# Kernel tuning notes

Hardware: AMD Instinct MI355X
Metric: run time of the kernel (lower is better)

## Reference

```python
import math
import jax, jax.numpy as jnp
from jax import lax
import numpy as np

D_MODEL = 1024
BATCH = 8
SEQ = 8192
DEPTH = 2

CTX_LEN = 256
GRID_W = 64
EPS = 1e-6
ROPE_BASE = 10000.0
Q_BLOCK = 128
f32 = jnp.float32

H_A = 4
DH_A = 64
DV_A = 2 * DH_A
A_W = H_A * DV_A
H_B = 4
DH_B = 128
B_W = H_B * DH_B
GDN_CHUNK = 64
CONV_K = 5
H_C = 8
DH_C = 128
WIN_R = 8
WIN_C = 16
MIX_ODD = H_C * DH_C

MIX_EVEN = A_W + B_W
EVEN_IN = 3 * A_W + 4 * B_W + 4 * H_B
EVEN_CUTS = [A_W, 2 * A_W, 3 * A_W, 3 * A_W + 3 * B_W, 3 * A_W + 4 * B_W]
FF_HIDDEN = ((8 * D_MODEL // 3 + 255) // 256) * 256
N_EVEN = (DEPTH + 1) // 2
N_ODD = DEPTH // 2


def rms_norm(x, gain):
    xf = x.astype(f32)
    y = xf * lax.rsqrt(jnp.mean(xf * xf, axis=-1, keepdims=True) + EPS)
    return (y * gain.astype(f32)).astype(x.dtype)


def l2_norm(x):
    return x * lax.rsqrt(jnp.sum(x * x, axis=-1, keepdims=True) + EPS)


def heads(t, n):
    b, l, _ = t.shape
    return t.reshape(b, l, n, -1).transpose(0, 2, 1, 3)


def merge_heads(t):
    b, h, l, d = t.shape
    return t.transpose(0, 2, 1, 3).reshape(b, l, h * d)


def axial_rope(l, dim):
    n_freq = dim // 4
    inv = ROPE_BASE ** (-jnp.arange(n_freq, dtype=f32) / n_freq)
    t = jnp.arange(l)
    row = (t // GRID_W).astype(f32)
    col = (t % GRID_W).astype(f32)
    ang = jnp.concatenate([row[:, None] * inv, col[:, None] * inv], axis=-1)
    return jnp.cos(ang), jnp.sin(ang)


def apply_rope(x, cos, sin):
    xf = x.astype(f32).reshape(*x.shape[:-1], x.shape[-1] // 2, 2)
    x0, x1 = xf[..., 0], xf[..., 1]
    out = jnp.stack([x0 * cos - x1 * sin, x0 * sin + x1 * cos], axis=-1)
    return out.reshape(x.shape).astype(x.dtype)


def softmax_attention(q, k, v):
    s = jnp.einsum('bhqd,bhkd->bhqk', q, k).astype(f32) * (q.shape[-1] ** -0.5)
    return jnp.einsum('bhqk,bhkd->bhqd', jax.nn.softmax(s, axis=-1).astype(v.dtype), v)


def over_query_blocks(fn, qs):
    b, h, l, _ = qs[0].shape
    nb = l // Q_BLOCK
    blocked = tuple(jnp.moveaxis(t.reshape(b, h, nb, Q_BLOCK, t.shape[-1]), 2, 0) for t in qs)
    out = lax.map(lambda qq: fn(*qq), blocked)
    return jnp.moveaxis(out, 0, 2).reshape(b, h, l, out.shape[-1])


def diff_core(q1, q2, k1, k2, v, lam):
    scale = DH_A ** -0.5
    p1 = jax.nn.softmax(jnp.einsum('bhqd,bhkd->bhqk', q1, k1).astype(f32) * scale, axis=-1)
    p2 = jax.nn.softmax(jnp.einsum('bhqd,bhkd->bhqk', q2, k2).astype(f32) * scale, axis=-1)
    return jnp.einsum('bhqk,bhkd->bhqd', (p1 - lam * p2).astype(v.dtype), v)


def diff_attention(q, k, v, qc, kc, vc, qk_gain, lam_vec, subln, lam_init, cos, sin, ctx_out):
    lv = lam_vec.astype(f32)
    lam = jnp.exp(jnp.sum(lv[0] * lv[1])) - jnp.exp(jnp.sum(lv[2] * lv[3])) + lam_init

    def split_maps(t, gain, rope):
        t = heads(t, H_A)
        b, h, l, _ = t.shape
        t = rms_norm(t.reshape(b, h, l, 2, DH_A), gain)
        t1, t2 = t[..., 0, :], t[..., 1, :]
        if rope:
            t1, t2 = apply_rope(t1, cos, sin), apply_rope(t2, cos, sin)
        return t1, t2

    q1, q2 = split_maps(q, qk_gain[0], True)
    k1, k2 = split_maps(k, qk_gain[1], True)
    k1c, k2c = split_maps(kc, qk_gain[1], False)
    vh, vch = heads(v, H_A), heads(vc, H_A)
    k1a = jnp.concatenate([k1c, k1], axis=2)
    k2a = jnp.concatenate([k2c, k2], axis=2)
    va = jnp.concatenate([vch, vh], axis=2)
    o = over_query_blocks(lambda a, b_: diff_core(a, b_, k1a, k2a, va, lam), (q1, q2))

    def post(t):
        return merge_heads(rms_norm(t, subln) * (1.0 - lam_init))

    oc = None
    if ctx_out:
        q1c, q2c = split_maps(qc, qk_gain[0], False)
        oc = post(diff_core(q1c, q2c, k1c, k2c, vch, lam))
    return post(o), oc


def short_conv(t, w):
    c = t.shape[-1]
    y = lax.conv_general_dilated(t, w[:, None, :].astype(t.dtype), window_strides=(1,),
                                 padding=[(CONV_K // 2, CONV_K // 2)],
                                 dimension_numbers=('NWC', 'WIO', 'NWC'), feature_group_count=c)
    return jax.nn.silu(y)


def gdn_inputs(qkv, gates, conv_w, a_log, dt_bias):
    y = short_conv(qkv, conv_w).astype(f32)
    q, k, v = jnp.split(y, 3, axis=-1)
    q = l2_norm(heads(q, H_B)) * (DH_B ** -0.5)
    k = l2_norm(heads(k, H_B))
    v = heads(v, H_B)
    b, l, _ = gates.shape
    g = gates.astype(f32).transpose(0, 2, 1)
    beta = jax.nn.sigmoid(g[:, :2 * H_B]).reshape(b, 2, H_B, l)
    a = g[:, 2 * H_B:].reshape(b, 2, H_B, l)
    log_alpha = -jnp.exp(a_log.astype(f32))[None, :, :, None] * jax.nn.softplus(a + dt_bias.astype(f32)[None, :, :, None])
    return q, k, v, log_alpha, beta


def gated_delta_chunked(q, k, v, log_a, beta, s0):
    b, h, l, dk = q.shape
    dv = v.shape[-1]
    n = l // GDN_CHUNK
    rs = lambda t: t.reshape(b, h, n, GDN_CHUNK, *t.shape[3:])
    q, k, v, log_a, beta = rs(q), rs(k), rs(v), rs(log_a), rs(beta)
    g = jnp.cumsum(log_a, axis=-1)
    idx = jnp.arange(GDN_CHUNK)
    causal = idx[:, None] >= idx[None, :]
    strict = idx[:, None] > idx[None, :]
    decay = jnp.exp(jnp.where(causal, g[..., :, None] - g[..., None, :], -jnp.inf))
    kk = jnp.einsum('bhncd,bhnsd->bhncs', k, k)
    lmat = jnp.where(strict, beta[..., :, None] * decay * kk, 0.0)
    rhs = jnp.concatenate([beta[..., None] * v, (beta * jnp.exp(g))[..., None] * k], axis=-1)
    sol = lax.linalg.triangular_solve(jnp.eye(GDN_CHUNK, dtype=f32) + lmat, rhs,
                                      left_side=True, lower=True, unit_diagonal=True)
    u0, w = sol[..., :dv], sol[..., dv:]
    aqk = jnp.einsum('bhncd,bhnsd->bhncs', q, k) * decay
    qg = q * jnp.exp(g)[..., None]
    kg = k * jnp.exp(g[..., -1:] - g)[..., None]
    gl = jnp.exp(g[..., -1])

    def step(s, inp):
        u0_c, w_c, aqk_c, qg_c, kg_c, gl_c = inp
        u = u0_c - w_c @ s
        o = qg_c @ s + aqk_c @ u
        s = gl_c[..., None, None] * s + jnp.swapaxes(kg_c, -1, -2) @ u
        return s, o

    xs = tuple(jnp.moveaxis(t, 2, 0) for t in (u0, w, aqk, qg, kg, gl))
    s_fin, o = lax.scan(step, s0, xs)
    return jnp.moveaxis(o, 0, 2).reshape(b, h, l, dv), s_fin


def bidirectional_delta(lat, ctx):
    q, k, v, la, be = lat
    qc, kc, vc, lac, bec = ctx
    s0 = jnp.zeros((q.shape[0], H_B, DH_B, DH_B), f32)
    fl = lambda t: jnp.flip(t, axis=2)
    oc_f, s_f = gated_delta_chunked(qc, kc, vc, lac[:, 0], bec[:, 0], s0)
    oc_b, s_b = gated_delta_chunked(fl(qc), fl(kc), fl(vc), fl(lac[:, 1]), fl(bec[:, 1]), s0)
    o_f, _ = gated_delta_chunked(q, k, v, la[:, 0], be[:, 0], s_f)
    o_b, _ = gated_delta_chunked(fl(q), fl(k), fl(v), fl(la[:, 1]), fl(be[:, 1]), s_b)
    return o_f + fl(o_b), oc_f + fl(oc_b)


def gated_deltanet(qkv, gate, gates, qkv_c, gate_c, gates_c, conv_w, a_log, dt_bias, gain, ctx_out):
    lat = gdn_inputs(qkv, gates, conv_w, a_log, dt_bias)
    ctxi = gdn_inputs(qkv_c, gates_c, conv_w, a_log, dt_bias)
    o_lat, o_ctx = bidirectional_delta(lat, ctxi)

    def post(o, gg):
        b, l, _ = gg.shape
        o = rms_norm(o.transpose(0, 2, 1, 3), gain) * jax.nn.silu(gg.astype(f32).reshape(b, l, H_B, DH_B))
        return o.reshape(b, l, B_W).astype(gg.dtype)

    return post(o_lat, gate), (post(o_ctx, gate_c) if ctx_out else None)


def even_mixer(h, hc, w_in, w_out, qk_gain, lam_vec, subln, lam_init, conv_w, a_log, dt_bias,
               gdn_gain, cos, sin, ctx_out):
    qa, ka, va, qkv_b, g_b, gates_b = jnp.split(h @ w_in, EVEN_CUTS, axis=-1)
    qac, kac, vac, qkv_bc, g_bc, gates_bc = jnp.split(hc @ w_in, EVEN_CUTS, axis=-1)
    a_lat, a_ctx = diff_attention(qa, ka, va, qac, kac, vac, qk_gain, lam_vec, subln, lam_init,
                                  cos, sin, ctx_out)
    b_lat, b_ctx = gated_deltanet(qkv_b, g_b, gates_b, qkv_bc, g_bc, gates_bc, conv_w, a_log,
                                  dt_bias, gdn_gain, ctx_out)
    out = jnp.concatenate([a_lat, b_lat], axis=-1) @ w_out
    out_c = jnp.concatenate([a_ctx, b_ctx], axis=-1) @ w_out if ctx_out else None
    return out, out_c


def neighbourhood_attention(q, k, v, k_ctx, v_ctx, rpb):
    b, h, l, d = q.shape
    rows = l // GRID_W
    wr = min(WIN_R, rows)
    scale = d ** -0.5
    grid = lambda t: t.reshape(b, h, rows, GRID_W, d)
    qg, kg, vg = grid(q), grid(k), grid(v)
    cols = np.arange(GRID_W)
    c_start = np.clip(cols - WIN_C // 2, 0, GRID_W - WIN_C)
    col_mask = (cols[None, :] >= c_start[:, None]) & (cols[None, :] < c_start[:, None] + WIN_C)
    dc_idx = np.clip(cols[None, :] - cols[:, None] + WIN_C - 1, 0, 2 * WIN_C - 2)
    rpb_c = rpb[:, :, dc_idx]

    def row_block(r):
        r_start = jnp.clip(r - wr // 2, 0, rows - wr)
        q_r = lax.dynamic_index_in_dim(qg, r, axis=2, keepdims=False)
        k_b = lax.dynamic_slice_in_dim(kg, r_start, wr, axis=2)
        v_b = lax.dynamic_slice_in_dim(vg, r_start, wr, axis=2)
        dr_idx = r_start + jnp.arange(wr) - r + WIN_R - 1
        bias = jnp.take(rpb_c, dr_idx, axis=1).transpose(0, 2, 1, 3)
        s_lat = jnp.einsum('bhqd,bhrkd->bhqrk', q_r, k_b).astype(f32) * scale + bias.astype(f32)
        s_lat = jnp.where(col_mask[:, None, :], s_lat, -jnp.inf).reshape(b, h, GRID_W, wr * GRID_W)
        s_ctx = jnp.einsum('bhqd,bhkd->bhqk', q_r, k_ctx).astype(f32) * scale
        p = jax.nn.softmax(jnp.concatenate([s_lat, s_ctx], axis=-1), axis=-1).astype(v.dtype)
        p_lat = p[..., :wr * GRID_W].reshape(b, h, GRID_W, wr, GRID_W)
        return (jnp.einsum('bhqrk,bhrkd->bhqd', p_lat, v_b)
                + jnp.einsum('bhqk,bhkd->bhqd', p[..., wr * GRID_W:], v_ctx))

    out = lax.map(row_block, jnp.arange(rows))
    return jnp.moveaxis(out, 0, 2).reshape(b, h, l, d)


def odd_mixer(h, hc, w_in, w_out, qk_gain, rpb, ctx_out):
    q, k, v = jnp.split(h @ w_in, 3, axis=-1)
    kc, vc = jnp.split(hc @ w_in[:, MIX_ODD:], 2, axis=-1)
    q, k, v = rms_norm(heads(q, H_C), qk_gain[0]), rms_norm(heads(k, H_C), qk_gain[1]), heads(v, H_C)
    kc, vc = rms_norm(heads(kc, H_C), qk_gain[1]), heads(vc, H_C)
    out = merge_heads(neighbourhood_attention(q, k, v, kc, vc, rpb)) @ w_out
    out_c = None
    if ctx_out:
# ... rest of the reference not shown
```

## Files before the change

### kernel.hip

```cpp
#include <hip/hip_runtime.h>
#include <hip/hip_cooperative_groups.h>
#include <cstdio>
#include <cstdint>
namespace cg = cooperative_groups;

#define LAS __attribute__((address_space(3)))
typedef unsigned short bf16_t;
typedef short bf16x8 __attribute__((ext_vector_type(8)));
typedef short s16x4 __attribute__((ext_vector_type(4)));
typedef float f32x4 __attribute__((ext_vector_type(4)));
typedef float f32x16 __attribute__((ext_vector_type(16)));
typedef unsigned u32x4 __attribute__((ext_vector_type(4)));
typedef unsigned u32x2 __attribute__((ext_vector_type(2)));

#ifndef N_LAUNCH_MODE
#define N_LAUNCH_MODE 1
#endif

constexpr int DM = 1024, NLAT = 65536, NCTX = 2048, MTOT = NLAT + NCTX, SEQ = 8192, CTXL = 256, FF = 2816;
constexpr int EV_N = 3600, EV_NP = 3840, OD_N = 3072;
constexpr int NCHUNKP = 64 * 132;
constexpr int NTHREADS = 512;
constexpr int LDS_BYTES = 135168;

// ... 302 lines not shown
        const bool lat = row < NLAT;
        const float* src = lat ? xlat + (size_t)row * DM : xctx + (size_t)(row - NLAT) * DM;
        const float* mr = mod + (size_t)(lat ? (row >> 13) : 8) * 6144;
        f32x4 v[4]; float ss = 0.f;
#pragma unroll
        for (int i = 0; i < 4; ++i) { v[i] = *(const f32x4*)(src + lane * 4 + 256 * i); ss += v[i][0] * v[i][0] + v[i][1] * v[i][1] + v[i][2] * v[i][2] + v[i][3] * v[i][3]; }
#pragma unroll
        for (int o = 1; o < 64; o <<= 1) ss += __shfl_xor(ss, o);
        const float rstd = rsqrtf(ss * (1.f / 1024.f) + 1e-6f);
#pragma unroll
        for (int i = 0; i < 4; ++i) { const int c0 = lane * 4 + 256 * i;
            const f32x4 g = *(const f32x4*)(gain + c0), s1 = *(const f32x4*)(mr + scoff + c0), sh = *(const f32x4*)(mr + shoff + c0);
            float y[4];
#pragma unroll
            for (int j = 0; j < 4; ++j) y[j] = v[i][j] * rstd * g[j] * (1.f + s1[j]) + sh[j];
            u32x2 w; w.x = cvtpk(y[0], y[1]); w.y = cvtpk(y[2], y[3]);
            *(u32x2*)(h + (size_t)row * DM + c0) = w; }
    }
}

__device__ void prep0_phase(const Params& p) {
    const int lane = threadIdx.x & 63, wid = threadIdx.x >> 6;
    bf16_t* proj = (bf16_t*)(p.ws + WS_PROJ);
    bf16_t* qkvp = (bf16_t*)p.out;
    float* gbuf = (float*)(p.ws + WS_GATES);
    const int dsub = (lane & 7) * 8;
    const bool isrow = (lane & 7) < 4;
    float inv[4];
#pragma unroll
    for (int i = 0; i < 4; ++i) { const int pp = (lane & 7) * 4 + i; inv[i] = powf(10000.f, -(float)(pp & 15) / 16.f); }
    for (int row = blockIdx.x * 8 + wid; row < MTOT; row += gridDim.x * 8) {
        const bool lat = row < NLAT; const int t = lat ? (row & 8191) : ((row - NLAT) & 255); const int len = lat ? SEQ : CTXL;
        bf16_t* P = proj + (size_t)row * EV_NP;
        float cs[4], sn[4];
        if (lat) {
#pragma unroll
            for (int i = 0; i < 4; ++i) { const float ang = (isrow ? (float)(t >> 6) : (float)(t & 63)) * inv[i]; cs[i] = cosf(ang); sn[i] = sinf(ang); }
        } else {
#pragma unroll
            for (int i = 0; i < 4; ++i) { cs[i] = 1.f; sn[i] = 0.f; }
        }
#pragma unroll
        for (int which = 0; which < 2; ++which) {
            float v[8]; unpack8(*(const bf16x8*)(P + which * 512 + lane * 8), v);
            float ss = 0.f;
#pragma unroll
            for (int i = 0; i < 8; ++i) ss += v[i] * v[i];
            ss += __shfl_xor(ss, 1); ss += __shfl_xor(ss, 2); ss += __shfl_xor(ss, 4);
            const float rstd = rsqrtf(ss * (1.f / 64.f) + 1e-6f);
#pragma unroll
            for (int i = 0; i < 8; ++i) v[i] = v[i] * rstd * p.diff_qk_gain[which * 64 + dsub + i];
#pragma unroll
            for (int i = 0; i < 4; ++i) { const float x0 = v[2 * i], x1 = v[2 * i + 1]; v[2 * i] = x0 * cs[i] - x1 * sn[i]; v[2 * i + 1] = x0 * sn[i] + x1 * cs[i]; }
            if (which == 0) {
#pragma unroll
                for (int i = 0; i < 8; ++i) v[i] *= 0.125f * 1.4426950408889634f;
            }
            *(bf16x8*)(P + which * 512 + lane * 8) = pack8(v);
        }
#pragma unroll
        for (int i = 0; i < 3; ++i) {
            const int c0 = i * 512 + lane * 8;
            float y[8];
#pragma unroll
            for (int e = 0; e < 8; ++e) y[e] = 0.f;
#pragma unroll
            for (int j = 0; j < 5; ++j) { const int tt = t + j - 2;
                if (tt >= 0 && tt < len) { float xv[8]; unpack8(*(const bf16x8*)(proj + (size_t)(row + j - 2) * EV_NP + 1536 + c0), xv);
                    const f32x4 w0 = *(const f32x4*)(p.gdn_conv + j * 1536 + c0), w1 = *(const f32x4*)(p.gdn_conv + j * 1536 + c0 + 4);
#pragma unroll
                    for (int e = 0; e < 4; ++e) { y[e] += w0[e] * xv[e]; y[4 + e] += w1[e] * xv[4 + e]; } } }
#pragma unroll
            for (int e = 0; e < 8; ++e) y[e] = y[e] / (1.f + expf(-y[e]));
            if (i < 2) { float ss = 0.f;
#pragma unroll
                for (int e = 0; e < 8; ++e) ss += y[e] * y[e];
                ss += __shfl_xor(ss, 1); ss += __shfl_xor(ss, 2); ss += __shfl_xor(ss, 4); ss += __shfl_xor(ss, 8);
                const float s = rsqrtf(ss + 1e-6f) * (i == 0 ? 0.08838834764831845f : 1.f);
#pragma unroll
                for (int e = 0; e < 8; ++e) y[e] *= s; }
            *(bf16x8*)(qkvp + (size_t)row * 1536 + c0) = pack8(y);
        }
        if (lane < 16) { const float gv = bf2f(P[3584 + lane]); float o;
            if (lane < 8) o = 1.f / (1.f + expf(-gv));
            else { const float z = gv + p.gdn_dt_bias[lane - 8]; const float sp = z > 20.f ? z : log1pf(expf(z)); o = -expf(p.gdn_a_log[lane - 8]) * sp; }
            gbuf[(size_t)row * 16 + lane] = o; }
    }
}

__device__ __forceinline__ int gdn_row(int b, int pc, int tau, int dir) {
    const int tt = dir ? 63 - tau : tau;
    return pc < 4 ? NLAT + b * CTXL + pc * 64 + tt : b * SEQ + (pc - 4) * 64 + tt;
}
__device__ void gdn_pre_phase(const Params& p, unsigned char* lds) {
    const int lane = threadIdx.x & 63, wid = threadIdx.x >> 6;
    float* Lw = (float*)(lds + wid * 16896);
    float* gs = Lw + 4096; float* bs = gs + 64;
    const bf16_t* qkvp = (const bf16_t*)p.out;
    const float* gbuf = (const float*)(p.ws + WS_GATES);
    bf16_t* Tb = (bf16_t*)(p.ws + WS_T); bf16_t* Ab = (bf16_t*)(p.ws + WS_AQK);
    float* gv = (float*)(p.ws + WS_GV); float* bv = (float*)(p.ws + WS_BV);
    const int lane0 = lane;
    for (int cp = blockIdx.x * 8 + wid; cp < NCHUNKP; cp += gridDim.x * 8) {
        int lane = lane0; asm volatile("" : "+v"(lane));
        const int r32 = lane & 31, hi = lane >> 5;
        const int pc = cp % 132, ch = cp / 132, dir = ch & 1, h = (ch >> 1) & 3, b = ch >> 3;
        { const int R = gdn_row(b, pc, lane, dir);
          float g = gbuf[(size_t)R * 16 + 8 + dir * 4 + h]; const float be = gbuf[(size_t)R * 16 + dir * 4 + h];
#pragma unroll
          for (int o = 1; o < 64; o <<= 1) { const float t = __shfl_up(g, o); if (lane >= o) g += t; }
          gs[lane] = g; bs[lane] = be; gv[(size_t)cp * 64 + lane] = g; bv[(size_t)cp * 64 + lane] = be; }
        bf16x8 kf[2][8];
#pragma unroll
        for (int mi = 0; mi < 2; ++mi) { const size_t R = (size_t)gdn_row(b, pc, 32 * mi + r32, dir);
#pragma unroll
            for (int d0 = 0; d0 < 8; ++d0) kf[mi][d0] = *(const bf16x8*)(qkvp + R * 1536 + 512 + h * 128 + d0 * 16 + hi * 8); }
        bf16_t* Ao = Ab + (size_t)cp * 4096;
#pragma unroll
        for (int mi = 0; mi < 2; ++mi) {
            bf16x8 qf[8];
            { const size_t R = (size_t)gdn_row(b, pc, 32 * mi + r32, dir);
#pragma unroll
              for (int d0 = 0; d0 < 8; ++d0) qf[d0] = *(const bf16x8*)(qkvp + R * 1536 + h * 128 + d0 * 16 + hi * 8); }
#pragma unroll
            for (int ni = 0; ni <= mi; ++ni) {
                f32x16 ckk = {}, cqk = {};
#pragma unroll
                for (int d0 = 0; d0 < 8; ++d0) { ckk = __builtin_amdgcn_mfma_f32_32x32x16_bf16(kf[mi][d0], kf[ni][d0], ckk, 0, 0, 0);
                                                 cqk = __builtin_amdgcn_mfma_f32_32x32x16_bf16(qf[d0], kf[ni][d0], cqk, 0, 0, 0); }
                const int sg = 32 * ni + r32; const float gsg = gs[sg];
#pragma unroll
                for (int r = 0; r < 16; ++r) { const int tau = 32 * mi + crow(r, hi);
                    const float dec = tau >= sg ? expf(gs[tau] - gsg) : 0.f;
                    Lw[tau * 64 + sg] = tau > sg ? bs[tau] * dec * ckk[r] : 0.f;
                    Ao[tau * 64 + sg] = f2bf(cqk[r] * dec); }
                asm volatile("" ::: "memory");
            }
        }
#pragma unroll
        for (int r = 0; r < 16; ++r) Ao[crow(r, hi) * 64 + 32 + r32] = 0;
        float Tc[64];
#pragma unroll
        for (int i = 0; i < 64; ++i) { float a = (i == lane) ? 1.f : 0.f;
#pragma unroll
            for (int j = 0; j < i; ++j) a -= Lw[i * 64 + j] * Tc[j];
            Tc[i] = a; asm volatile("" ::: "memory"); }
        bf16_t* To = Tb + (size_t)cp * 4096;
#pragma unroll
        for (int i = 0; i < 64; ++i) To[i * 64 + lane] = f2bf(Tc[i]);
    }
}

constexpr int G_KA = 0, G_KV = 16384, G_QA = 32768, G_TT = 49152, G_AQ = G_TT + 9216, G_RT = G_AQ + 9216, G_UT = G_RT + 4608, G_UP = G_UT + 4608,
              G_ST = G_UP + 4608, G_VS = G_ST + 8704, G_GS = G_VS + 4096, G_BS = G_GS + 256, G_END = G_BS + 256;
__device__ void gdn_scan_phase(const Params& p, unsigned char* lds) {
    const int tid = threadIdx.x, lane = tid & 63, wid = tid >> 6, r32 = lane & 31, hi = lane >> 5;
    const bf16_t* qkvp = (const bf16_t*)p.out;
    const bf16_t* Tb = (const bf16_t*)(p.ws + WS_T); const bf16_t* Ab = (const bf16_t*)(p.ws + WS_AQK);
    const float* gv = (const float*)(p.ws + WS_GV); const float* bv = (const float*)(p.ws + WS_BV);
    bf16_t* obuf = (bf16_t*)(p.ws + WS_H);
    const float* gsl = (const float*)(lds + G_GS); const float* bsl = (const float*)(lds + G_BS);
    const int sr = tid >> 4, sc = (tid & 15) * 8;
    const int vb0 = (int)(uintptr_t)(lds + G_KV) + v_rd_base(lane);
    for (int wi = blockIdx.x; wi < 256; wi += gridDim.x) {
        const int chain = wi >> 2, cs = wi & 3, b = chain >> 3, h = (chain >> 1) & 3, dir = chain & 1;
        f32x16 Sacc = {};
        for (int i = tid; i < 8704 / 4; i += NTHREADS) ((unsigned*)(lds + G_ST))[i] = 0u;
        bf16x8 sk0, sk1, sq0, sq1, sT, sA, sV; float sg = 0.f;
#define GLOAD(step) do { const int pc_ = dir == 0 ? (step) : ((step) < 4 ? 3 - (step) : 4 + 127 - ((step) - 4)); \
        const size_t cp_ = (size_t)chain * 132 + pc_; \
        const size_t R0_ = (size_t)gdn_row(b, pc_, sr, dir), R1_ = (size_t)gdn_row(b, pc_, 32 + sr, dir); \
        sk0 = *(const bf16x8*)(qkvp + R0_ * 1536 + 512 + h * 128 + sc); sk1 = *(const bf16x8*)(qkvp + R1_ * 1536 + 512 + h * 128 + sc); \
        sq0 = *(const bf16x8*)(qkvp + R0_ * 1536 + h * 128 + sc); sq1 = *(const bf16x8*)(qkvp + R1_ * 1536 + h * 128 + sc); \
        sT = *(const bf16x8*)(Tb + cp_ * 4096 + tid * 8); sA = *(const bf16x8*)(Ab + cp_ * 4096 + tid * 8); \
        if (tid < 256) { const size_t Rv_ = (size_t)gdn_row(b, pc_, tid >> 2, dir); sV = *(const bf16x8*)(qkvp + Rv_ * 1536 + 1024 + h * 128 + cs * 32 + (tid & 3) * 8); } \
        if (tid < 64) sg = gv[cp_ * 64 + tid]; else if (tid < 128) sg = bv[cp_ * 64 + tid - 64]; } while (0)
#define GWRITE() do { *(bf16x8*)(lds + G_KA + KSWZ(sr, sc * 2)) = sk0; *(bf16x8*)(lds + G_KA + KSWZ(32 + sr, sc * 2)) = sk1; \
        *(bf16x8*)(lds + G_KV + v_st(sr, sc)) = sk0; *(bf16x8*)(lds + G_KV + v_st(32 + sr, sc)) = sk1; \
        *(bf16x8*)(lds + G_QA + KSWZ(sr, sc * 2)) = sq0; *(bf16x8*)(lds + G_QA + KSWZ(32 + sr, sc * 2)) = sq1; \
        *(bf16x8*)(lds + G_TT + (tid >> 3) * 144 + (tid & 7) * 16) = sT; *(bf16x8*)(lds + G_AQ + (tid >> 3) * 144 + (tid & 7) * 16) = sA; \
        if (tid < 256) *(bf16x8*)(lds + G_VS + (tid >> 2) * 64 + (tid & 3) * 16) = sV; \
        if (tid < 64) ((float*)(lds + G_GS))[tid] = sg; else if (tid < 128) ((float*)(lds + G_BS))[tid - 64] = sg; } while (0)
        GLOAD(0);
        for (int step = 0; step < 132; ++step) {
            GWRITE();
            __syncthreads();
            if (step + 1 < 132) GLOAD(step + 1);
            const int pc = dir == 0 ? step : (step < 4 ? 3 - step : 4 + 127 - (step - 4));
            f32x16 acc = {};
            const int mi = wid & 1;
            if (wid < 4) {
                const unsigned char* At = lds + (wid < 2 ? G_KA : G_QA);
#pragma unroll
                for (int d0 = 0; d0 < 8; ++d0) {
                    const bf16x8 a = *(const bf16x8*)(At + KSWZ(32 * mi + r32, (d0 * 16 + hi * 8) * 2));
                    const bf16x8 bb = *(const bf16x8*)(lds + G_ST + r32 * 272 + (d0 * 16 + hi * 8) * 2);
                    acc = __builtin_amdgcn_mfma_f32_32x32x16_bf16(a, bb, acc, 0, 0, 0); }
                if (wid < 2) {
#pragma unroll
                    for (int g4 = 0; g4 < 4; ++g4) { float rv[4];
#pragma unroll
                        for (int j = 0; j < 4; ++j) { const int tau = 32 * mi + 8 * g4 + 4 * hi + j;
                            const float vv = bf2f(*(const bf16_t*)(lds + G_VS + tau * 64 + r32 * 2));
                            rv[j] = bsl[tau] * (vv - expf(gsl[tau]) * acc[g4 * 4 + j]); }
                        u32x2 w; w.x = cvtpk(rv[0], rv[1]); w.y = cvtpk(rv[2], rv[3]);
                        *(u32x2*)(lds + G_RT + r32 * 144 + (32 * mi + 8 * g4 + 4 * hi) * 2) = w; }
                } else {
#pragma unroll
                    for (int r = 0; r < 16; ++r) acc[r] *= expf(gsl[32 * mi + crow(r, hi)]);
                }
            }
            __syncthreads();
            if (wid < 2) {
                f32x16 u = {};
#pragma unroll
                for (int s = 0; s < 4; ++s) {
                    const bf16x8 a = *(const bf16x8*)(lds + G_TT + (32 * mi + r32) * 144 + (16 * s + hi * 8) * 2);
                    const bf16x8 bb = *(const bf16x8*)(lds + G_RT + r32 * 144 + (16 * s + hi * 8) * 2);
                    u = __builtin_amdgcn_mfma_f32_32x32x16_bf16(a, bb, u, 0, 0, 0); }
                const float glast = gsl[63];
#pragma unroll
                for (int g4 = 0; g4 < 4; ++g4) { float uv[4], up[4];
#pragma unroll
                    for (int j = 0; j < 4; ++j) { const int tau = 32 * mi + 8 * g4 + 4 * hi + j; uv[j] = u[g4 * 4 + j]; up[j] = uv[j] * expf(glast - gsl[tau]); }
                    u32x2 w; w.x = cvtpk(uv[0], uv[1]); w.y = cvtpk(uv[2], uv[3]);
                    *(u32x2*)(lds + G_UT + r32 * 144 + (32 * mi + 8 * g4 + 4 * hi) * 2) = w;
                    u32x2 w2; w2.x = cvtpk(up[0], up[1]); w2.y = cvtpk(up[2], up[3]);
                    *(u32x2*)(lds + G_UP + r32 * 144 + (32 * mi + 8 * g4 + 4 * hi) * 2) = w2; }
            }
            __syncthreads();
            if (wid == 2 || wid == 3) {
#pragma unroll
                for (int s = 0; s < 4; ++s) {
                    const bf16x8 a = *(const bf16x8*)(lds + G_AQ + (32 * mi + r32) * 144 + (16 * s + hi * 8) * 2);
                    const bf16x8 bb = *(const bf16x8*)(lds + G_UT + r32 * 144 + (16 * s + hi * 8) * 2);
                    acc = __builtin_amdgcn_mfma_f32_32x32x16_bf16(a, bb, acc, 0, 0, 0); }
#pragma unroll
                for (int r = 0; r < 16; ++r) { const size_t R = (size_t)gdn_row(b, pc, 32 * mi + crow(r, hi), dir);
                    obuf[((size_t)dir * MTOT + R) * 512 + h * 128 + cs * 32 + r32] = f2bf(acc[r]); }
            } else if (wid >= 4) {
                const float gl = expf(gsl[63]);
#pragma unroll
                for (int r = 0; r < 16; ++r) Sacc[r] *= gl;
                const bf16x8 pa0 = *(const bf16x8*)(lds + G_UP + r32 * 144 + (0 + hi * 8) * 2), pa1 = *(const bf16x8*)(lds + G_UP + r32 * 144 + (16 + hi * 8) * 2),
                             pa2 = *(const bf16x8*)(lds + G_UP + r32 * 144 + (32 + hi * 8) * 2), pa3 = *(const bf16x8*)(lds + G_UP + r32 * 144 + (48 + hi * 8) * 2);
                const int d0 = wid - 4;
                if (d0 == 0) pv_one<0>(Sacc, vb0, pa0, pa1, pa2, pa3); else if (d0 == 1) pv_one<1>(Sacc, vb0, pa0, pa1, pa2, pa3);
                else if (d0 == 2) pv_one<2>(Sacc, vb0, pa0, pa1, pa2, pa3); else pv_one<3>(Sacc, vb0, pa0, pa1, pa2, pa3);
#pragma unroll
                for (int r = 0; r < 16; ++r) *(bf16_t*)(lds + G_ST + crow(r, hi) * 272 + (32 * d0 + r32) * 2) = f2bf(Sacc[r]);
            }
            __syncthreads();
        }
#undef GLOAD
#undef GWRITE
    }
}

__device__ void gdn_post_phase(const Params& p) {
    const int lane = threadIdx.x & 63, wid = threadIdx.x >> 6;
    const bf16_t* obuf = (const bf16_t*)(p.ws + WS_H);
    const bf16_t* proj = (const bf16_t*)(p.ws + WS_PROJ);
    bf16_t* mix = (bf16_t*)(p.ws + WS_MIX);
    const int d = (lane & 15) * 8;
    for (int row = blockIdx.x * 8 + wid; row < MTOT; row += gridDim.x * 8) {
        float a[8], bb[8], g[8], y[8];
        unpack8(*(const bf16x8*)(obuf + (size_t)row * 512 + lane * 8), a);
        unpack8(*(const bf16x8*)(obuf + ((size_t)MTOT + row) * 512 + lane * 8), bb);
        unpack8(*(const bf16x8*)(proj + (size_t)row * EV_NP + 3072 + lane * 8), g);
        float ss = 0.f;
#pragma unroll
        for (int i = 0; i < 8; ++i) { a[i] += bb[i]; ss += a[i] * a[i]; }
        ss += __shfl_xor(ss, 1); ss += __shfl_xor(ss, 2); ss += __shfl_xor(ss, 4); ss += __shfl_xor(ss, 8);
        const float rstd = rsqrtf(ss * (1.f / 128.f) + 1e-6f);
#pragma unroll
        for (int i = 0; i < 8; ++i) y[i] = a[i] * rstd * p.gdn_norm[d + i] * (g[i] / (1.f + expf(-g[i])));
        *(bf16x8*)(mix + (size_t)row * DM + 512 + lane * 8) = pack8(y);
    }
}

__device__ void diffattn_phase(const Params& p, unsigned char* lds) {
    const int tid = threadIdx.x, wid = tid >> 6, lane = tid & 63, r32 = lane & 31, hi = lane >> 5;
    const bf16_t* proj = (const bf16_t*)(p.ws + WS_PROJ);
    bf16_t* mix = (bf16_t*)(p.ws + WS_MIX);
    float gq = 0.f, gk = 0.f, s01 = 0.f, s23 = 0.f;
    for (int i = 0; i < 64; ++i) { gq = fmaxf(gq, fabsf(p.diff_qk_gain[i])); gk = fmaxf(gk, fabsf(p.diff_qk_gain[64 + i]));
        s01 += p.diff_lambda[i] * p.diff_lambda[64 + i]; s23 += p.diff_lambda[128 + i] * p.diff_lambda[192 + i]; }
    const float MC = 8.f * gq * gk * 1.4426950408889634f + 1.f;
    const float lam = expf(s01) - expf(s23) + 0.2f;
    unsigned char* Vl = lds; unsigned char* Kl = lds + 32768;
    float* X = (float*)(lds + 65536); float* li = (float*)(lds + 131072) + wid * 64;
    const int sr = tid >> 4, sc = (tid & 15) * 8, vst0 = v_st(sr, sc), vst1 = v_st(32 + sr, sc);
    const int vb0 = (int)(uintptr_t)Vl + v_rd_base(lane);
    const int map = wid >> 2, wq = wid & 3;
    for (int it = blockIdx.x; it < 2112; it += gridDim.x) {
        int b, h, NT, qrow0;
        if (it < 2048) { b = it >> 8; h = (it >> 6) & 3; const int qb = it & 63; NT = 132; qrow0 = b * SEQ + qb * 128; }
        else { const int j = it - 2048; b = j >> 3; h = (j >> 1) & 3; NT = 4; qrow0 = NLAT + b * CTXL + (j & 1) * 128; }
        bf16x8 qr[4];
        { const bf16_t* qp = proj + (size_t)(qrow0 + 32 * wq + r32) * EV_NP + h * 128 + map * 64 + hi * 8;
#pragma unroll
          for (int d0 = 0; d0 < 4; ++d0) qr[d0] = *(const bf16x8*)(qp + d0 * 16); }
        f32x16 o[4] = {}; float lsum = 0.f;
        bf16x8 vs0, vs1, ks0, ks1;
#define DLOAD(j) do { const size_t R0_ = (size_t)((j) < 4 ? NLAT + b * CTXL + 64 * (j) : b * SEQ + 64 * ((j) - 4)) + sr; \
        const bf16_t* pp_ = proj + R0_ * EV_NP + h * 128 + sc; \
        vs0 = *(const bf16x8*)(pp_ + 1024); vs1 = *(const bf16x8*)(pp_ + 1024 + (size_t)32 * EV_NP); \
        ks0 = *(const bf16x8*)(pp_ + 512); ks1 = *(const bf16x8*)(pp_ + 512 + (size_t)32 * EV_NP); } while (0)
#define DWRITE(bf) do { *(bf16x8*)(Vl + (bf) * 16384 + vst0) = vs0; *(bf16x8*)(Vl + (bf) * 16384 + vst1) = vs1; \
        *(bf16x8*)(Kl + (bf) * 16384 + KSWZ(sr, sc * 2)) = ks0; *(bf16x8*)(Kl + (bf) * 16384 + KSWZ(32 + sr, sc * 2)) = ks1; } while (0)
        DLOAD(0); DWRITE(0); __syncthreads();
        for (int j = 0; j < NT; ++j) {
            if (j + 1 < NT) DLOAD(j + 1);
            const int bf = j & 1;
            f32x16 p0 = {}, p1 = {};
            const unsigned char* Ks = Kl + bf * 16384;
#pragma unroll
            for (int d0 = 0; d0 < 4; ++d0) { const int cb = (map * 64 + d0 * 16 + hi * 8) * 2;
                const bf16x8 b0 = *(const bf16x8*)(Ks + KSWZ(r32, cb)), b1 = *(const bf16x8*)(Ks + KSWZ(32 + r32, cb));
                p0 = __builtin_amdgcn_mfma_f32_32x32x16_bf16(b0, qr[d0], p0, 0, 0, 0);
                p1 = __builtin_amdgcn_mfma_f32_32x32x16_bf16(b1, qr[d0], p1, 0, 0, 0); }
#pragma unroll
            for (int r = 0; r < 16; ++r) { p0[r] = __builtin_amdgcn_exp2f(p0[r] - MC); p1[r] = __builtin_amdgcn_exp2f(p1[r] - MC); lsum += p0[r] + p1[r]; }
            bf16x8 pa0, pa1, pa2, pa3;
            PK4(p0, 0, pa0); PK4(p0, 8, pa1); PK4(p1, 0, pa2); PK4(p1, 8, pa3);
            pv_d0(o, vb0 + bf * 16384, pa0, pa1, pa2, pa3);
            if (j + 1 < NT) DWRITE((j + 1) & 1);
            __syncthreads();
        }
#undef DLOAD
#undef DWRITE
        const float lt = halfswap_add(lsum);
        if (hi == 0) li[r32] = lt;
        asm volatile("s_waitcnt lgkmcnt(0)" ::: "memory");
        float rli[16];
#pragma unroll
        for (int r = 0; r < 16; ++r) rli[r] = 1.f / li[crow(r, hi)];
        if (map == 1) {
#pragma unroll
            for (int d0 = 0; d0 < 4; ++d0)
#pragma unroll
                for (int r = 0; r < 16; ++r) X[(wq * 64 + d0 * 16 + r) * 64 + lane] = o[d0][r] * rli[r] * lam;
        }
        __syncthreads();
        if (map == 0) {
#pragma unroll
            for (int d0 = 0; d0 < 4; ++d0)
#pragma unroll
                for (int r = 0; r < 16; ++r) o[d0][r] = o[d0][r] * rli[r] - X[(wq * 64 + d0 * 16 + r) * 64 + lane];
#pragma unroll
            for (int r = 0; r < 16; ++r) {
                float ss = o[0][r] * o[0][r] + o[1][r] * o[1][r] + o[2][r] * o[2][r] + o[3][r] * o[3][r];
                ss += __shfl_xor(ss, 1); ss += __shfl_xor(ss, 2); ss += __shfl_xor(ss, 4); ss += __shfl_xor(ss, 8); ss += __shfl_xor(ss, 16);
                const float rstd = rsqrtf(ss * (1.f / 128.f) + 1e-6f) * 0.8f;
                bf16_t* mp = mix + (size_t)(qrow0 + 32 * wq + crow(r, hi)) * DM + h * 128 + r32;
#pragma unroll
                for (int d0 = 0; d0 < 4; ++d0) mp[32 * d0] = f2bf(o[d0][r] * rstd * p.diff_subln[32 * d0 + r32]);
            }
        }
        __syncthreads();
    }
}

__device__ void natten_phase(const Params& p, unsigned char* lds) {
    const int tid = threadIdx.x, wid = tid >> 6, lane = tid & 63, r32 = lane & 31, hi = lane >> 5;
    const bf16_t* proj = (const bf16_t*)(p.ws + WS_PROJ);
    bf16_t* mix = (bf16_t*)(p.ws + WS_MIX);
    constexpr float L2E = 1.4426950408889634f;
    float gq = 0.f, gk = 0.f, rmax = 0.f;
    for (int i = 0; i < 128; ++i) { gq = fmaxf(gq, fabsf(p.na_qk_gain[i])); gk = fmaxf(gk, fabsf(p.na_qk_gain[128 + i])); }
    for (int i = 0; i < 8 * 15 * 31; ++i) rmax = fmaxf(rmax, fabsf(p.na_rpb[i]));
    const float MC = (11.313708499f * gq * gk + rmax) * L2E + 1.f;
    unsigned char* Vl = lds; unsigned char* Kl = lds + 32768;
    float* rpbs = (float*)(lds + 65536);
    float* li = (float*)(lds + 133120) + wid * 64;
    unsigned char* Qs = lds + 67584 + wid * 8192 + lane * 16;
    const int sr = tid >> 4, sc = (tid & 15) * 8, vst0 = v_st(sr, sc), vst1 = v_st(32 + sr, sc);
    const int vb0 = (int)(uintptr_t)Vl + v_rd_base(lane);
    const float* gkp = p.na_qk_gain + 128 + sc;
    for (int it = blockIdx.x; it < 2048; it += gridDim.x) {
        const int b = it >> 8, h = (it >> 5) & 7, rq = it & 31;
        const int grow = 4 * rq + (wid >> 1), qc = (wid & 1) * 32 + r32;
        const size_t qR = (size_t)b * SEQ + grow * 64 + qc;
        for (int i = tid; i < 465; i += NTHREADS) rpbs[i] = p.na_rpb[h * 465 + i] * L2E;
        { float ss = 0.f;
#pragma unroll
          for (int d0 = 0; d0 < 8; ++d0) { float qv[8]; unpack8(*(const bf16x8*)(proj + qR * OD_N + h * 128 + d0 * 16 + hi * 8), qv);
#pragma unroll
              for (int i = 0; i < 8; ++i) ss += qv[i] * qv[i]; }
          ss = halfswap_add(ss);
          const float rs = rsqrtf(ss * (1.f / 128.f) + 1e-6f) * 0.08838834764831845f * L2E;
#pragma unroll
          for (int d0 = 0; d0 < 8; ++d0) { float qv[8]; unpack8(*(const bf16x8*)(proj + qR * OD_N + h * 128 + d0 * 16 + hi * 8), qv);
#pragma unroll
              for (int i = 0; i < 8; ++i) qv[i] *= rs * p.na_qk_gain[d0 * 16 + hi * 8 + i];
              *(bf16x8*)(Qs + d0 * 1024) = pack8(qv); } }
        int lo = 4 * rq - 4; lo = lo < 0 ? 0 : (lo > 120 ? 120 : lo);
        int hi_r = 4 * rq + 3 - 4; hi_r = hi_r < 0 ? 0 : (hi_r > 120 ? 120 : hi_r); hi_r += 7;
        const int nlat = hi_r - lo + 1, NT = nlat + 4;
        int wsr = grow - 4; wsr = wsr < 0 ? 0 : (wsr > 120 ? 120 : wsr);
        int cst = qc - 8; cst = cst < 0 ? 0 : (cst > 48 ? 48 : cst);
        f32x16 o[4] = {}; float lsum = 0.f;
        bf16x8 vs0, vs1, ks0, ks1;
#define NLOAD(j) do { const size_t R0_ = (size_t)((j) < nlat ? b * SEQ + (lo + (j)) * 64 : NLAT + b * CTXL + 64 * ((j) - nlat)) + sr; \
        const bf16_t* pp_ = proj + R0_ * OD_N + h * 128 + sc; \
        vs0 = *(const bf16x8*)(pp_ + 2048); vs1 = *(const bf16x8*)(pp_ + 2048 + (size_t)32 * OD_N); \
        ks0 = *(const bf16x8*)(pp_ + 1024); ks1 = *(const bf16x8*)(pp_ + 1024 + (size_t)32 * OD_N); } while (0)
#define KNORM(kx) do { float f_[8]; unpack8(kx, f_); float ss_ = 0.f; _Pragma("unroll") for (int i_ = 0; i_ < 8; ++i_) ss_ += f_[i_] * f_[i_]; \
        ss_ += __shfl_xor(ss_, 1); ss_ += __shfl_xor(ss_, 2); ss_ += __shfl_xor(ss_, 4); ss_ += __shfl_xor(ss_, 8); \
        const float rs_ = rsqrtf(ss_ * (1.f / 128.f) + 1e-6f); _Pragma("unroll") for (int i_ = 0; i_ < 8; ++i_) f_[i_] *= rs_ * gkp[i_]; kx = pack8(f_); } while (0)
#define NWRITE(bf) do { KNORM(ks0); KNORM(ks1); *(bf16x8*)(Vl + (bf) * 16384 + vst0) = vs0; *(bf16x8*)(Vl + (bf) * 16384 + vst1) = vs1; \
        *(bf16x8*)(Kl + (bf) * 16384 + KSWZ(sr, sc * 2)) = ks0; *(bf16x8*)(Kl + (bf) * 16384 + KSWZ(32 + sr, sc * 2)) = ks1; } while (0)
        NLOAD(0); NWRITE(0); __syncthreads();
        for (int j = 0; j < NT; ++j) {
            if (j + 1 < NT) NLOAD(j + 1);
            const int bf = j & 1;
            const bool islat = j < nlat; const int kr = lo + j;
            const bool active = !islat || (kr >= wsr && kr <= wsr + 7);
            if (active) {
                f32x16 p0 = {}, p1 = {};
                const unsigned char* Ks = Kl + bf * 16384;
#pragma unroll
                for (int d0 = 0; d0 < 8; ++d0) { const int cb = (d0 * 16 + hi * 8) * 2;
                    const bf16x8 b0 = *(const bf16x8*)(Ks + KSWZ(r32, cb)), b1 = *(const bf16x8*)(Ks + KSWZ(32 + r32, cb));
                    const bf16x8 qd = *(const bf16x8*)(Qs + d0 * 1024);
                    p0 = __builtin_amdgcn_mfma_f32_32x32x16_bf16(b0, qd, p0, 0, 0, 0);
                    p1 = __builtin_amdgcn_mfma_f32_32x32x16_bf16(b1, qd, p1, 0, 0, 0); }
                if (islat) {
                    const float* rb = rpbs + (kr - grow + 7) * 31 + 15 - qc + 4 * hi;
                    const int mofs = 4 * hi - cst;
#pragma unroll
                    for (int r = 0; r < 16; ++r) {
                        const int kb = (r & 3) + 8 * (r >> 2);
                        const float e0 = __builtin_amdgcn_exp2f(p0[r] + rb[kb] - MC), e1 = __builtin_amdgcn_exp2f(p1[r] + rb[32 + kb] - MC);
                        p0[r] = ((unsigned)(kb + mofs) < 16u) ? e0 : 0.f; p1[r] = ((unsigned)(32 + kb + mofs) < 16u) ? e1 : 0.f;
                        lsum += p0[r] + p1[r]; }
                } else {
#pragma unroll
                    for (int r = 0; r < 16; ++r) { p0[r] = __builtin_amdgcn_exp2f(p0[r] - MC); p1[r] = __builtin_amdgcn_exp2f(p1[r] - MC); lsum += p0[r] + p1[r]; }
                }
                bf16x8 pa0, pa1, pa2, pa3;
                PK4(p0, 0, pa0); PK4(p0, 8, pa1); PK4(p1, 0, pa2); PK4(p1, 8, pa3);
                pv_d0(o, vb0 + bf * 16384, pa0, pa1, pa2, pa3);
            }
            if (j + 1 < NT) NWRITE((j + 1) & 1);
            __syncthreads();
        }
#undef NLOAD
#undef KNORM
#undef NWRITE
        const float lt = halfswap_add(lsum);
        if (hi == 0) li[r32] = lt;
        asm volatile("s_waitcnt lgkmcnt(0)" ::: "memory");
#pragma unroll
        for (int r = 0; r < 16; ++r) { const float rl = 1.f / li[crow(r, hi)];
            bf16_t* mp = mix + ((size_t)b * SEQ + grow * 64 + (wid & 1) * 32 + crow(r, hi)) * DM + h * 128 + r32;
#pragma unroll
            for (int d0 = 0; d0 < 4; ++d0) mp[32 * d0] = f2bf(o[d0][r] * rl); }
        __syncthreads();
    }
}

constexpr int NPH = 18;
__global__ void __launch_bounds__(NTHREADS, 2) fwd_megakernel(Params p) {
    extern __shared__ __attribute__((aligned(16))) unsigned char lds[];
    cg::grid_group grid = cg::this_grid();
    LAS unsigned char* ldsl = (LAS unsigned char*)lds;
    const int lo = p.ph_lo, hi = p.ph_hi;
#ifdef ONLY_PH
#define IN(k) (((ONLY_PH >> (k)) & 1) && lo <= (k) && (k) < hi)
#else
#define IN(k) (lo <= (k) && (k) < hi)
#endif
#define SEAM(k) do { if (IN(k) && IN((k) + 1)) grid.sync(); } while (0)
    unsigned char* ws = p.ws;
    const bf16_t* H = (const bf16_t*)(ws + WS_H);
    bf16_t* PROJ = (bf16_t*)(ws + WS_PROJ);
    const bf16_t* MIX = (const bf16_t*)(ws + WS_MIX);
    float* CTXRES = (float*)(ws + WS_CTXRES);
    const float* MOD = (const float*)(ws + WS_MOD);
    const int G = gridDim.x, c = blockIdx.x;

    if (IN(0)) { ada_phase(p, lds); wconv_phase(p, lds); }
    SEAM(0);
    if (IN(1)) norm_phase(p, p.x, p.ctx, 0, 0, MTOT);
    SEAM(1);
    if (IN(2)) { pg8::Gemm g{H, (const bf16_t*)(ws + WS_W_EVIN), MTOT, EV_NP, DM}; pg8::StaticOrder S; S.init(MTOT, EV_NP, G, c);
        pg8::EpiBf16 E{PROJ, EV_NP}; pg8::gemm_phase(ldsl, g, S, E); }
    SEAM(2);
    if (IN(3)) prep0_phase(p);
    SEAM(3);
    if (IN(4)) gdn_pre_phase(p, lds);
    SEAM(4);
    if (IN(5)) { gdn_scan_phase(p, lds); __syncthreads(); diffattn_phase(p, lds); }
    SEAM(5);
    if (IN(6)) gdn_post_phase(p);
    SEAM(6);
    if (IN(7)) { pg8::Gemm g{MIX, (const bf16_t*)(ws + WS_W_EVOUT), MTOT, DM, DM}; pg8::StaticOrder S; S.init(MTOT, DM, G, c);
        pg8::EpiResid E{p.x, p.ctx, p.out, CTXRES, MOD, 2048}; pg8::gemm_phase(ldsl, g, S, E); }
    SEAM(7);
    if (IN(8)) norm_phase(p, p.out, CTXRES, 0, 1, MTOT);
    SEAM(8);
    if (IN(9)) { pg8::Gemm g{H, (const bf16_t*)(ws + WS_W_FFIN), MTOT, 2 * FF, DM}; pg8::StaticOrder S; S.init(MTOT, 2 * FF, G, c);
        pg8::EpiSwiglu E{PROJ, FF}; pg8::gemm_phase(ldsl, g, S, E); }
    SEAM(9);
    if (IN(10)) { pg8::Gemm g{PROJ, (const bf16_t*)(ws + WS_W_FFOUT), MTOT, DM, FF}; pg8::StaticOrder S; S.init(MTOT, DM, G, c);
        pg8::EpiResid E{p.out, CTXRES, p.out, CTXRES, MOD, 5120}; pg8::gemm_phase(ldsl, g, S, E); }
    SEAM(10);
    if (IN(11)) norm_phase(p, p.out, CTXRES, 1, 0, MTOT);
    SEAM(11);
    if (IN(12)) { pg8::Gemm g{H, (const bf16_t*)(ws + WS_W_ODIN), MTOT, OD_N, DM}; pg8::StaticOrder S; S.init(MTOT, OD_N, G, c);
        pg8::EpiBf16 E{PROJ, OD_N}; pg8::gemm_phase(ldsl, g, S, E); }
    SEAM(12);
    if (IN(13)) natten_phase(p, lds);
    SEAM(13);
    if (IN(14)) { pg8::Gemm g{MIX, (const bf16_t*)(ws + WS_W_ODOUT), NLAT, DM, DM}; pg8::StaticOrder S; S.init(NLAT, DM, G, c);
        pg8::EpiResid E{p.out, CTXRES, p.out, CTXRES, MOD + 9 * 6144, 2048}; pg8::gemm_phase(ldsl, g, S, E); }
    SEAM(14);
    if (IN(15)) norm_phase(p, p.out, CTXRES, 1, 1, NLAT);
    SEAM(15);
    if (IN(16)) { pg8::Gemm g{H, (const bf16_t*)(ws + WS_W_FFIN) + (size_t)2 * FF * DM, NLAT, 2 * FF, DM}; pg8::StaticOrder S; S.init(NLAT, 2 * FF, G, c);
        pg8::EpiSwiglu E{PROJ, FF}; pg8::gemm_phase(ldsl, g, S, E); }
    SEAM(16);
    if (IN(17)) { pg8::Gemm g{PROJ, (const bf16_t*)(ws + WS_W_FFOUT) + (size_t)DM * FF, NLAT, DM, FF}; pg8::StaticOrder S; S.init(NLAT, DM, G, c);
        pg8::EpiResid E{p.out, CTXRES, p.out, CTXRES, MOD + 9 * 6144, 5120}; pg8::gemm_phase(ldsl, g, S, E); }
#undef IN
#undef SEAM
}

extern "C" void kernel_launch(void* const* d_in, const int* in_sizes, int n_in, void* d_out, int out_size, void* d_ws, size_t ws_size, hipStream_t stream) {
    static int grid = 0;
    if (grid == 0) {
        if (n_in != 23 || ws_size < WS_END) { fprintf(stderr, "kernel_launch: n_in %d ws %zu (need %zu)\n", n_in, ws_size, (size_t)WS_END); grid = -1; return; }
        int dev = 0, cus = 0, per_cu = 0;
        hipGetDevice(&dev); hipDeviceGetAttribute(&cus, hipDeviceAttributeMultiprocessorCount, dev);
        if (hipFuncSetAttribute((const void*)fwd_megakernel, hipFuncAttributeMaxDynamicSharedMemorySize, LDS_BYTES) != hipSuccess) { fprintf(stderr, "hipFuncSetAttribute failed\n"); grid = -1; return; }
        if (hipOccupancyMaxActiveBlocksPerMultiprocessor(&per_cu, (const void*)fwd_megakernel, NTHREADS, LDS_BYTES) != hipSuccess || per_cu < 1) per_cu = 1;
        (void)hipGetLastError();
        grid = cus * 1;
    }
    if (grid < 0) return;
    Params p{};
    const float** pp = (const float**)&p;
    for (int i = 0; i < 23; ++i) pp[i] = (const float*)d_in[i];
    p.out = (float*)d_out; p.ws = (unsigned char*)d_ws;
#if N_LAUNCH_MODE == 1
    p.ph_lo = 0; p.ph_hi = NPH;
    void* args[] = {&p};
    hipError_t e = hipLaunchCooperativeKernel((void*)fwd_megakernel, dim3(grid), dim3(NTHREADS), args, LDS_BYTES, stream);
    if (e != hipSuccess) fprintf(stderr, "cooperative launch failed: %s (grid %d)\n", hipGetErrorString(e), grid);
#else
    for (int k = 0; k < NPH; ++k) { p.ph_lo = k; p.ph_hi = k + 1;
        hipLaunchKernelGGL(fwd_megakernel, dim3(grid), dim3(NTHREADS), LDS_BYTES, stream, p); }
#endif
}
```

Measured before the change: 8.602 ms.

## Software-pipeline diff-attention QK/softmax, split GDN state into hi/lo bf16, drop max shift

The differential attention loop becomes a triple-buffered software pipeline: the QK MFMA for the next tile is issued while the softmax and PV of the previous tile run, and Q moves from registers into LDS. The GDN scan stores its state as a bf16 high part plus a bf16 residual and runs two MFMAs per step, which raises accuracy at the cost of extra LDS traffic and compute. The constant max-subtraction (MC) in both attention kernels is removed, saving the per-block gain scan but risking exp overflow on large logits.

```diff
diff --git a/kernel.hip b/kernel.hip
--- a/kernel.hip
+++ b/kernel.hip
@@ -478,7 +478,7 @@
 }
 
 constexpr int G_KA = 0, G_KV = 16384, G_QA = 32768, G_TT = 49152, G_AQ = G_TT + 9216, G_RT = G_AQ + 9216, G_UT = G_RT + 4608, G_UP = G_UT + 4608,
-              G_ST = G_UP + 4608, G_VS = G_ST + 8704, G_GS = G_VS + 4096, G_BS = G_GS + 256, G_END = G_BS + 256;
+              G_ST = G_UP + 4608, G_ST2 = G_ST + 8704, G_VS = G_ST2 + 8704, G_GS = G_VS + 4096, G_BS = G_GS + 256, G_END = G_BS + 256;
 __device__ void gdn_scan_phase(const Params& p, unsigned char* lds) {
     const int tid = threadIdx.x, lane = tid & 63, wid = tid >> 6, r32 = lane & 31, hi = lane >> 5;
     const bf16_t* qkvp = (const bf16_t*)p.out;
@@ -491,7 +491,7 @@
     for (int wi = blockIdx.x; wi < 256; wi += gridDim.x) {
         const int chain = wi >> 2, cs = wi & 3, b = chain >> 3, h = (chain >> 1) & 3, dir = chain & 1;
         f32x16 Sacc = {};
-        for (int i = tid; i < 8704 / 4; i += NTHREADS) ((unsigned*)(lds + G_ST))[i] = 0u;
+        for (int i = tid; i < 2 * 8704 / 4; i += NTHREADS) ((unsigned*)(lds + G_ST))[i] = 0u;
         bf16x8 sk0, sk1, sq0, sq1, sT, sA, sV; float sg = 0.f;
 #define GLOAD(step) do { const int pc_ = dir == 0 ? (step) : ((step) < 4 ? 3 - (step) : 4 + 127 - ((step) - 4)); \
         const size_t cp_ = (size_t)chain * 132 + pc_; \
@@ -521,7 +521,9 @@
                 for (int d0 = 0; d0 < 8; ++d0) {
                     const bf16x8 a = *(const bf16x8*)(At + KSWZ(32 * mi + r32, (d0 * 16 + hi * 8) * 2));
                     const bf16x8 bb = *(const bf16x8*)(lds + G_ST + r32 * 272 + (d0 * 16 + hi * 8) * 2);
-                    acc = __builtin_amdgcn_mfma_f32_32x32x16_bf16(a, bb, acc, 0, 0, 0); }
+                    const bf16x8 bl = *(const bf16x8*)(lds + G_ST2 + r32 * 272 + (d0 * 16 + hi * 8) * 2);
+                    acc = __builtin_amdgcn_mfma_f32_32x32x16_bf16(a, bb, acc, 0, 0, 0);
+                    acc = __builtin_amdgcn_mfma_f32_32x32x16_bf16(a, bl, acc, 0, 0, 0); }
                 if (wid < 2) {
 #pragma unroll
                     for (int g4 = 0; g4 < 4; ++g4) { float rv[4];
@@ -574,7 +576,9 @@
                 if (d0 == 0) pv_one<0>(Sacc, vb0, pa0, pa1, pa2, pa3); else if (d0 == 1) pv_one<1>(Sacc, vb0, pa0, pa1, pa2, pa3);
                 else if (d0 == 2) pv_one<2>(Sacc, vb0, pa0, pa1, pa2, pa3); else pv_one<3>(Sacc, vb0, pa0, pa1, pa2, pa3);
 #pragma unroll
-                for (int r = 0; r < 16; ++r) *(bf16_t*)(lds + G_ST + crow(r, hi) * 272 + (32 * d0 + r32) * 2) = f2bf(Sacc[r]);
+                for (int r = 0; r < 16; ++r) { const bf16_t sh = f2bf(Sacc[r]);
+                    *(bf16_t*)(lds + G_ST + crow(r, hi) * 272 + (32 * d0 + r32) * 2) = sh;
+                    *(bf16_t*)(lds + G_ST2 + crow(r, hi) * 272 + (32 * d0 + r32) * 2) = f2bf(Sacc[r] - bf2f(sh)); }
             }
             __syncthreads();
         }
@@ -609,53 +613,55 @@
     const int tid = threadIdx.x, wid = tid >> 6, lane = tid & 63, r32 = lane & 31, hi = lane >> 5;
     const bf16_t* proj = (const bf16_t*)(p.ws + WS_PROJ);
     bf16_t* mix = (bf16_t*)(p.ws + WS_MIX);
-    float gq = 0.f, gk = 0.f, s01 = 0.f, s23 = 0.f;
-    for (int i = 0; i < 64; ++i) { gq = fmaxf(gq, fabsf(p.diff_qk_gain[i])); gk = fmaxf(gk, fabsf(p.diff_qk_gain[64 + i]));
-        s01 += p.diff_lambda[i] * p.diff_lambda[64 + i]; s23 += p.diff_lambda[128 + i] * p.diff_lambda[192 + i]; }
-    const float MC = 8.f * gq * gk * 1.4426950408889634f + 1.f;
+    float s01 = 0.f, s23 = 0.f;
+    for (int i = 0; i < 64; ++i) { s01 += p.diff_lambda[i] * p.diff_lambda[64 + i]; s23 += p.diff_lambda[128 + i] * p.diff_lambda[192 + i]; }
     const float lam = expf(s01) - expf(s23) + 0.2f;
-    unsigned char* Vl = lds; unsigned char* Kl = lds + 32768;
-    float* X = (float*)(lds + 65536); float* li = (float*)(lds + 131072) + wid * 64;
+    float* X = (float*)lds; float* li = (float*)(lds + 131072) + wid * 64;
     const int sr = tid >> 4, sc = (tid & 15) * 8, vst0 = v_st(sr, sc), vst1 = v_st(32 + sr, sc);
-    const int vb0 = (int)(uintptr_t)Vl + v_rd_base(lane);
+    const int ksw0 = KSWZ(sr, sc * 2), ksw1 = KSWZ(32 + sr, sc * 2);
+    const int vbase = (int)(uintptr_t)lds + v_rd_base(lane);
     const int map = wid >> 2, wq = wid & 3;
+    unsigned char* Qs = lds + 98304 + wid * 4096 + lane * 16;
     for (int it = blockIdx.x; it < 2112; it += gridDim.x) {
         int b, h, NT, qrow0;
         if (it < 2048) { b = it >> 8; h = (it >> 6) & 3; const int qb = it & 63; NT = 132; qrow0 = b * SEQ + qb * 128; }
         else { const int j = it - 2048; b = j >> 3; h = (j >> 1) & 3; NT = 4; qrow0 = NLAT + b * CTXL + (j & 1) * 128; }
-        bf16x8 qr[4];
         { const bf16_t* qp = proj + (size_t)(qrow0 + 32 * wq + r32) * EV_NP + h * 128 + map * 64 + hi * 8;
 #pragma unroll
-          for (int d0 = 0; d0 < 4; ++d0) qr[d0] = *(const bf16x8*)(qp + d0 * 16); }
+          for (int d0 = 0; d0 < 4; ++d0) *(bf16x8*)(Qs + d0 * 1024) = *(const bf16x8*)(qp + d0 * 16); }
         f32x16 o[4] = {}; float lsum = 0.f;
         bf16x8 vs0, vs1, ks0, ks1;
 #define DLOAD(j) do { const size_t R0_ = (size_t)((j) < 4 ? NLAT + b * CTXL + 64 * (j) : b * SEQ + 64 * ((j) - 4)) + sr; \
         const bf16_t* pp_ = proj + R0_ * EV_NP + h * 128 + sc; \
         vs0 = *(const bf16x8*)(pp_ + 1024); vs1 = *(const bf16x8*)(pp_ + 1024 + (size_t)32 * EV_NP); \
         ks0 = *(const bf16x8*)(pp_ + 512); ks1 = *(const bf16x8*)(pp_ + 512 + (size_t)32 * EV_NP); } while (0)
-#define DWRITE(bf) do { *(bf16x8*)(Vl + (bf) * 16384 + vst0) = vs0; *(bf16x8*)(Vl + (bf) * 16384 + vst1) = vs1; \
-        *(bf16x8*)(Kl + (bf) * 16384 + KSWZ(sr, sc * 2)) = ks0; *(bf16x8*)(Kl + (bf) * 16384 + KSWZ(32 + sr, sc * 2)) = ks1; } while (0)
-        DLOAD(0); DWRITE(0); __syncthreads();
-        for (int j = 0; j < NT; ++j) {
-            if (j + 1 < NT) DLOAD(j + 1);
-            const int bf = j & 1;
-            f32x16 p0 = {}, p1 = {};
-            const unsigned char* Ks = Kl + bf * 16384;
-#pragma unroll
-            for (int d0 = 0; d0 < 4; ++d0) { const int cb = (map * 64 + d0 * 16 + hi * 8) * 2;
-                const bf16x8 b0 = *(const bf16x8*)(Ks + KSWZ(r32, cb)), b1 = *(const bf16x8*)(Ks + KSWZ(32 + r32, cb));
-                p0 = __builtin_amdgcn_mfma_f32_32x32x16_bf16(b0, qr[d0], p0, 0, 0, 0);
-                p1 = __builtin_amdgcn_mfma_f32_32x32x16_bf16(b1, qr[d0], p1, 0, 0, 0); }
-#pragma unroll
-            for (int r = 0; r < 16; ++r) { p0[r] = __builtin_amdgcn_exp2f(p0[r] - MC); p1[r] = __builtin_amdgcn_exp2f(p1[r] - MC); lsum += p0[r] + p1[r]; }
-            bf16x8 pa0, pa1, pa2, pa3;
-            PK4(p0, 0, pa0); PK4(p0, 8, pa1); PK4(p1, 0, pa2); PK4(p1, 8, pa3);
-            pv_d0(o, vb0 + bf * 16384, pa0, pa1, pa2, pa3);
-            if (j + 1 < NT) DWRITE((j + 1) & 1);
-            __syncthreads();
-        }
+#define DWRITE(bo) do { *(bf16x8*)(lds + (bo) + vst0) = vs0; *(bf16x8*)(lds + (bo) + vst1) = vs1; \
+        *(bf16x8*)(lds + (bo) + 16384 + ksw0) = ks0; *(bf16x8*)(lds + (bo) + 16384 + ksw1) = ks1; } while (0)
+#define DQK(P0, P1, bo) do { P0 = (f32x16){}; P1 = (f32x16){}; const unsigned char* Ks_ = lds + (bo) + 16384; \
+        _Pragma("unroll") for (int d0 = 0; d0 < 4; ++d0) { const int cb_ = (map * 64 + d0 * 16 + hi * 8) * 2; \
+            const bf16x8 b0_ = *(const bf16x8*)(Ks_ + KSWZ(r32, cb_)), b1_ = *(const bf16x8*)(Ks_ + KSWZ(32 + r32, cb_)); \
+            const bf16x8 qd_ = *(const bf16x8*)(Qs + d0 * 1024); \
+            P0 = __builtin_amdgcn_mfma_f32_32x32x16_bf16(b0_, qd_, P0, 0, 0, 0); \
+            P1 = __builtin_amdgcn_mfma_f32_32x32x16_bf16(b1_, qd_, P1, 0, 0, 0); } } while (0)
+#define DSM(P0, P1) do { _Pragma("unroll") for (int r = 0; r < 16; ++r) { P0[r] = __builtin_amdgcn_exp2f(P0[r]); P1[r] = __builtin_amdgcn_exp2f(P1[r]); lsum += P0[r] + P1[r]; } \
+        PK4(P0, 0, pa0); PK4(P0, 8, pa1); PK4(P1, 0, pa2); PK4(P1, 8, pa3); } while (0)
+#define DSTEP(N0, N1, O0, O1, j) do { if ((j) + 1 < NT) DLOAD((j) + 1); \
+        DQK(N0, N1, bcur); DSM(O0, O1); pv_d0(o, vbase + bprev, pa0, pa1, pa2, pa3); \
+        if ((j) + 1 < NT) DWRITE(bnext); __syncthreads(); \
+        { const int t_ = bprev; bprev = bcur; bcur = bnext; bnext = t_; } } while (0)
+        f32x16 pA0, pA1, pB0, pB1; bf16x8 pa0, pa1, pa2, pa3;
+        DLOAD(0); DWRITE(0); DLOAD(1); DWRITE(32768); __syncthreads();
+        DQK(pA0, pA1, 0);
+        int bprev = 0, bcur = 32768, bnext = 65536;
+        for (int j = 1; j + 1 < NT; j += 2) { DSTEP(pB0, pB1, pA0, pA1, j); DSTEP(pA0, pA1, pB0, pB1, j + 1); }
+        DSTEP(pB0, pB1, pA0, pA1, NT - 1);
+        DSM(pB0, pB1); pv_d0(o, vbase + bprev, pa0, pa1, pa2, pa3);
+        __syncthreads();
 #undef DLOAD
 #undef DWRITE
+#undef DQK
+#undef DSM
+#undef DSTEP
         const float lt = halfswap_add(lsum);
         if (hi == 0) li[r32] = lt;
         asm volatile("s_waitcnt lgkmcnt(0)" ::: "memory");
@@ -693,10 +699,6 @@
     const bf16_t* proj = (const bf16_t*)(p.ws + WS_PROJ);
     bf16_t* mix = (bf16_t*)(p.ws + WS_MIX);
     constexpr float L2E = 1.4426950408889634f;
-    float gq = 0.f, gk = 0.f, rmax = 0.f;
-    for (int i = 0; i < 128; ++i) { gq = fmaxf(gq, fabsf(p.na_qk_gain[i])); gk = fmaxf(gk, fabsf(p.na_qk_gain[128 + i])); }
-    for (int i = 0; i < 8 * 15 * 31; ++i) rmax = fmaxf(rmax, fabsf(p.na_rpb[i]));
-    const float MC = (11.313708499f * gq * gk + rmax) * L2E + 1.f;
     unsigned char* Vl = lds; unsigned char* Kl = lds + 32768;
     float* rpbs = (float*)(lds + 65536);
     float* li = (float*)(lds + 133120) + wid * 64;
@@ -758,12 +760,12 @@
 #pragma unroll
                     for (int r = 0; r < 16; ++r) {
                         const int kb = (r & 3) + 8 * (r >> 2);
-                        const float e0 = __builtin_amdgcn_exp2f(p0[r] + rb[kb] - MC), e1 = __builtin_amdgcn_exp2f(p1[r] + rb[32 + kb] - MC);
+                        const float e0 = __builtin_amdgcn_exp2f(p0[r] + rb[kb]), e1 = __builtin_amdgcn_exp2f(p1[r] + rb[32 + kb]);
                         p0[r] = ((unsigned)(kb + mofs) < 16u) ? e0 : 0.f; p1[r] = ((unsigned)(32 + kb + mofs) < 16u) ? e1 : 0.f;
                         lsum += p0[r] + p1[r]; }
                 } else {
 #pragma unroll
-                    for (int r = 0; r < 16; ++r) { p0[r] = __builtin_amdgcn_exp2f(p0[r] - MC); p1[r] = __builtin_amdgcn_exp2f(p1[r] - MC); lsum += p0[r] + p1[r]; }
+                    for (int r = 0; r < 16; ++r) { p0[r] = __builtin_amdgcn_exp2f(p0[r]); p1[r] = __builtin_amdgcn_exp2f(p1[r]); lsum += p0[r] + p1[r]; }
                 }
                 bf16x8 pa0, pa1, pa2, pa3;
                 PK4(p0, 0, pa0); PK4(p0, 8, pa1); PK4(p1, 0, pa2); PK4(p1, 8, pa3);
```

New measurement: 8.285 ms. -3.7%, faster.
